# Performance work log

Measured on AMD Instinct MI355X. Metric: run time of the kernel, lower is better.

## Reference

```python
"""Hybrid decoder trunk: DEPTH layers, each a macaron pair of half-step SwiGLU FFNs around a
parallel two-branch token mixer (causal multi-scale pooling + chunked causal spatial gating),
with sandwich RMSNorm around every sub-layer.

Inputs : x (BATCH, SEQ, D_MODEL) float32 plus per-layer parameters stacked on a leading DEPTH axis.
Output : (BATCH, SEQ, D_MODEL).
"""
import jax, jax.numpy as jnp
from jax import lax

D_MODEL = 2048
BATCH = 4
SEQ = 4096
DEPTH = 4

D_FF = 5632
POOL_WINDOWS = (2, 4, 8, 16)
N_POOL_GROUPS = len(POOL_WINDOWS)
POOL_WIDTH = 1024
POOL_GROUP_DIM = POOL_WIDTH // N_POOL_GROUPS
SGU_HEADS = 8
SGU_HEAD_DIM = 128
SGU_WIDTH = SGU_HEADS * SGU_HEAD_DIM
CHUNK = 128
IN_PROJ_WIDTH = POOL_WIDTH + 2 * SGU_WIDTH + 2 * D_MODEL
MACARON_WEIGHT = 0.5
EPS = 1e-6


def rmsnorm(x, g):
    xf = x.astype(jnp.float32)
    var = jnp.mean(xf * xf, axis=-1, keepdims=True)
    return (xf * lax.rsqrt(var + EPS)).astype(x.dtype) * g


def swiglu(h, w_up, w_down):
    gate, up = jnp.split(h @ w_up, 2, axis=-1)
    return (jax.nn.silu(gate) * up) @ w_down


def pool_mixer(p, w_group, scale):
    """Causal multi-scale average pooling minus identity, per-group linear map, per-channel scale.
    p: (B, S, POOL_WIDTH); w_group: (G, C, C); scale: (POOL_WIDTH,)."""
    B, S, _ = p.shape
    maxw = POOL_WINDOWS[-1]
    pf = p.astype(jnp.float32)
    cs = jnp.cumsum(pf, axis=1)
    cs_pad = jnp.pad(cs, ((0, 0), (maxw, 0), (0, 0)))
    pos = jnp.arange(1, S + 1, dtype=jnp.int32)
    outs = []
    for g, w in enumerate(POOL_WINDOWS):
        sl = slice(g * POOL_GROUP_DIM, (g + 1) * POOL_GROUP_DIM)
        prev = cs_pad[:, maxw - w: maxw - w + S, sl]
        cnt = jnp.minimum(pos, w).astype(jnp.float32)[None, :, None]
        outs.append((cs[:, :, sl] - prev) / cnt - pf[:, :, sl])
    d = jnp.stack(outs, axis=2).astype(p.dtype)
    y = jnp.einsum('bsgc,gcd->bsgd', d, w_group)
    return y.reshape(B, S, POOL_WIDTH) * scale


def spatial_gating(u, v, v_gain, w_s, b_s):
    """Chunked causal spatial gating unit: u * (tril(W_s) v + b) within 128-position chunks.
    u, v: (B, S, SGU_WIDTH); w_s: (H, CHUNK, CHUNK); b_s: (H, CHUNK)."""
    B, S, _ = u.shape
    n_chunks = S // CHUNK
    v = rmsnorm(v, v_gain)
    vc = v.reshape(B, n_chunks, CHUNK, SGU_HEADS, SGU_HEAD_DIM)
    w = w_s * jnp.tril(jnp.ones((CHUNK, CHUNK), dtype=w_s.dtype))
    s = jnp.einsum('hts,bnshc->bnthc', w, vc) + b_s.T[None, None, :, :, None]
    return u * s.reshape(B, S, SGU_WIDTH)


def setup_inputs(seed: int = 0) -> dict:
    key = jax.random.key(seed)
    ks = jax.random.split(key, 32)
    L, D = DEPTH, D_MODEL

    def dense(k, shape, fan_in):
        return jax.random.normal(k, shape, jnp.float32) * (fan_in ** -0.5)

    def gain(k, shape):
        return 1.0 + 0.05 * jax.random.normal(k, shape, jnp.float32)

    return {
        "x": jax.random.normal(ks[0], (BATCH, SEQ, D), jnp.float32),
        "g_ffn1_pre": gain(ks[1], (L, D)),
        "w_ffn1_up": dense(ks[2], (L, D, 2 * D_FF), D),
        "w_ffn1_down": dense(ks[3], (L, D_FF, D), D_FF),
        "g_ffn1_post": gain(ks[4], (L, D)),
        "g_mix_pre": gain(ks[5], (L, D)),
        "w_in": dense(ks[6], (L, D, IN_PROJ_WIDTH), D),
        "pool_group_w": dense(ks[7], (L, N_POOL_GROUPS, POOL_GROUP_DIM, POOL_GROUP_DIM), POOL_GROUP_DIM),
        "pool_scale": gain(ks[8], (L, POOL_WIDTH)),
        "w_pool_out": dense(ks[9], (L, POOL_WIDTH, D), POOL_WIDTH),
        "sgu_v_gain": gain(ks[10], (L, SGU_WIDTH)),
        "sgu_w_s": dense(ks[11], (L, SGU_HEADS, CHUNK, CHUNK), CHUNK),
        "sgu_b_s": gain(ks[12], (L, SGU_HEADS, CHUNK)),
        "w_sgu_out": dense(ks[13], (L, SGU_WIDTH, D), SGU_WIDTH),
        "w_out": dense(ks[14], (L, D, D), D),
        "g_mix_post": gain(ks[15], (L, D)),
        "g_ffn2_pre": gain(ks[16], (L, D)),
        "w_ffn2_up": dense(ks[17], (L, D, 2 * D_FF), D),
        "w_ffn2_down": dense(ks[18], (L, D_FF, D), D_FF),
        "g_ffn2_post": gain(ks[19], (L, D)),
    }


def reference(x, g_ffn1_pre, w_ffn1_up, w_ffn1_down, g_ffn1_post, g_mix_pre, w_in,
              pool_group_w, pool_scale, w_pool_out, sgu_v_gain, sgu_w_s, sgu_b_s,
              w_sgu_out, w_out, g_mix_post, g_ffn2_pre, w_ffn2_up, w_ffn2_down, g_ffn2_post):
    splits = (POOL_WIDTH, POOL_WIDTH + SGU_WIDTH, POOL_WIDTH + 2 * SGU_WIDTH,
              POOL_WIDTH + 2 * SGU_WIDTH + D_MODEL)
    for i in range(DEPTH):
        f = swiglu(rmsnorm(x, g_ffn1_pre[i]), w_ffn1_up[i], w_ffn1_down[i])
        x = x + MACARON_WEIGHT * rmsnorm(f, g_ffn1_post[i])

        h = rmsnorm(x, g_mix_pre[i])
        p, u, v, ga, gb = jnp.split(h @ w_in[i], splits, axis=-1)
        y_a = pool_mixer(p, pool_group_w[i], pool_scale[i]) @ w_pool_out[i]
        y_b = spatial_gating(jax.nn.gelu(u), jax.nn.gelu(v), sgu_v_gain[i],
                             sgu_w_s[i], sgu_b_s[i]) @ w_sgu_out[i]
        m = jax.nn.sigmoid(ga) * y_a + jax.nn.sigmoid(gb) * y_b
        x = x + rmsnorm(m @ w_out[i], g_mix_post[i])

        f = swiglu(rmsnorm(x, g_ffn2_pre[i]), w_ffn2_up[i], w_ffn2_down[i])
        x = x + MACARON_WEIGHT * rmsnorm(f, g_ffn2_post[i])
    return x
```

## Files before the change

kernel.hip:

```cpp
#include <hip/hip_runtime.h>
#include <cstdio>
#include <cstdint>

#ifndef MK_ONE_LAUNCH
#define MK_ONE_LAUNCH 1
#endif

namespace pg8 {
#define PG8_LAS __attribute__((address_space(3)))
typedef unsigned short bf16_t;
typedef short bf16x8 __attribute__((ext_vector_type(8)));
typedef float f32x4 __attribute__((ext_vector_type(4)));
typedef float f32x2 __attribute__((ext_vector_type(2)));
typedef unsigned u32x4 __attribute__((ext_vector_type(4)));
typedef unsigned u32x2 __attribute__((ext_vector_type(2)));
constexpr int BM = 256, BK = 64, HALF = 128, HTB = HALF * BK * 2  , STAGE_BYTES = 8 * HTB, NXCD = 8, WGM = 8;

__host__ __device__ __forceinline__ int lds_byte(int r, int c) { const int st = (r >> 4) * 2 + (c >> 5), rr = r & 15, cc = c & 31, ob = rr * 64 + cc * 2; return st * 1024 + (ob ^ (((ob >> 9) & 1) << 5)); }
__host__ __device__ __forceinline__ void stage_rc(int b, int& R, int& C) { const int st = b / 1024, sb = b % 1024, swz = sb ^ (((sb >> 9) & 1) << 5); R = (st >> 1) * 16 + swz / 64; C = (st & 1) * 32 + (swz % 64) / 2; }
__host__ __device__ __forceinline__ int perm32(int rho) { const int n = rho >> 4, i = rho & 15; return 8 * (i >> 2) + 4 * n + (i & 3); }

struct Unit { int pm, pn; };
struct Gemm { const bf16_t* A; const bf16_t* Bt; int M, N, K, lda, ldb, a_pn_koff; };

// ... 92 lines not shown
#pragma unroll
        for (int ai = 0; ai < 2; ++ai)
#pragma unroll
            for (int m = 0; m < 4; ++m) { const size_t off = (size_t)(row0 + ai * HALF + m * 16) * 2048 + col0;
#pragma unroll
                for (int bj = 0; bj < 2; ++bj) { const u32x4 a = *(const u32x4*)(SGA + off + bj * HALF), b = *(const u32x4*)(SGB + off + bj * HALF);
#pragma unroll
                    for (int k = 0; k < 4; ++k) { const float rl = bf_lo(a[k]) * __builtin_amdgcn_rcpf(fmaxf(bf_lo(b[k]), 1e-30f)), rh = bf_hi(a[k]) * __builtin_amdgcn_rcpf(fmaxf(bf_hi(b[k]), 1e-30f));
                        acc[ai][bj][m][k >> 1][(k & 1) * 2] *= rl; acc[ai][bj][m][k >> 1][(k & 1) * 2 + 1] *= rh; } } }
    }
    __device__ __forceinline__ void operator()(const f32x4 (&acc)[2][2][4][2], const Unit& u, int wr, int wc, int fr, int fq) const {
        const int row0 = u.pm * BM + wr * 64 + fr, col0 = u.pn * BM + wc * 32 + 8 * fq;
#pragma unroll
        for (int ai = 0; ai < 2; ++ai)
#pragma unroll
            for (int m = 0; m < 4; ++m) { const size_t off = (size_t)(row0 + ai * HALF + m * 16) * 2048 + col0;
#pragma unroll
                for (int bj = 0; bj < 2; ++bj) { const u32x4 b = *(const u32x4*)(SGB + off + bj * HALF);
                    const f32x4 s0 = {fmaxf(bf_lo(b[0]), 1e-30f), fmaxf(bf_hi(b[0]), 1e-30f), fmaxf(bf_lo(b[1]), 1e-30f), fmaxf(bf_hi(b[1]), 1e-30f)};
                    const f32x4 s1 = {fmaxf(bf_lo(b[2]), 1e-30f), fmaxf(bf_hi(b[2]), 1e-30f), fmaxf(bf_lo(b[3]), 1e-30f), fmaxf(bf_hi(b[3]), 1e-30f)};
                    *(u32x4*)(O + off + bj * HALF) = pack8(acc[ai][bj][m][0] * s0, acc[ai][bj][m][1] * s1); } }
    }
};

template <class Epi, class Sched, bool ALIGN_EPI = false, bool SP2 = false>
__device__ __forceinline__ void gemm_phase(PG8_LAS unsigned char* lds, const Gemm g, const Sched& S, const Epi& E) {
    int tid = threadIdx.x; asm volatile("" : "+v"(tid));
    const int wid = __builtin_amdgcn_readfirstlane(tid >> 6), lane = tid & 63, wr = wid >> 2, wc = wid & 3, fr = lane & 15, fq = lane >> 4;
    const int K = g.K, nt = K / BK;
    unsigned voffA[2], voffB[2];
#pragma unroll
    for (int i = 0; i < 2; ++i) { int R, C; stage_rc(tid * 16 + i * 8192, R, C); const int Rb = Epi::PERM ? ((R & ~31) + perm32(R & 31)) : R;
        voffA[i] = (unsigned)(R * g.lda + C) * 2u; voffB[i] = (unsigned)(Rb * g.ldb + C) * 2u; }
    const size_t kstep = (size_t)(BK * 2);
    const size_t hstepA = (size_t)HALF * g.lda * 2, hstepB = (size_t)HALF * g.ldb * 2;
    const size_t tstepA = 2 * hstepA, tstepB = 2 * hstepB;
    const unsigned ldsw = (unsigned)wid * 1024u;
    const int aoff = lds_byte(wr * 64 + fr, fq * 8), boff = lds_byte(wc * 32 + fr, fq * 8);
#define PG8_SA(b, h) (((b) * 2 + (h)) * HTB)
#define PG8_SB(b, h) ((4 + (b) * 2 + (h)) * HTB)
#define PG8_STAGE(bufoff, gbase, voff) do { _Pragma("unroll") for (int _i = 0; _i < 2; ++_i) \
        __builtin_amdgcn_global_load_lds((const unsigned*)((const char*)(gbase) + (voff)[_i]), (PG8_LAS unsigned*)(lds + (bufoff) + ldsw + _i * 8192), 16, 0, 0); } while (0)
#define PG8_LDA(dst, b, h) do { _Pragma("unroll") for (int m = 0; m < 4; ++m) _Pragma("unroll") for (int k = 0; k < 2; ++k) dst[m][k] = *(const PG8_LAS bf16x8*)(lds + PG8_SA(b, h) + aoff + m * 2048 + k * 1024); } while (0)
#define PG8_LDB(dst, b, h) do { _Pragma("unroll") for (int n = 0; n < 2; ++n) _Pragma("unroll") for (int k = 0; k < 2; ++k) dst[n][k] = *(const PG8_LAS bf16x8*)(lds + PG8_SB(b, h) + boff + n * 2048 + k * 1024); } while (0)
#define PG8_MMA(ai, bj, At, Bt) do { __builtin_amdgcn_s_setprio(1); _Pragma("unroll") for (int m = 0; m < 4; ++m) _Pragma("unroll") for (int n = 0; n < 2; ++n) _Pragma("unroll") for (int k = 0; k < 2; ++k) \
        acc[ai][bj][m][n] = __builtin_amdgcn_mfma_f32_16x16x32_bf16(Bt[n][k], At[m][k], acc[ai][bj][m][n], 0, 0, 0); __builtin_amdgcn_s_setprio(0); } while (0)
#define PG8_WAIT_V(n) asm volatile("s_waitcnt vmcnt(" #n ")" ::: "memory")
#define PG8_WAIT_L(n) asm volatile("s_waitcnt lgkmcnt(" #n ")" ::: "memory")
#define PG8_BAR __builtin_amdgcn_s_barrier()
#define PG8_SCHED __builtin_amdgcn_sched_barrier(0)
#define PG8_UNIT_PTRS(u, pa, pb) do { const char* _a = (const char*)g.A + (size_t)(u).pm * tstepA + (size_t)(u).pn * (size_t)g.a_pn_koff * 2; const char* _b = (const char*)g.Bt + (size_t)(u).pn * tstepB; \
        if (Epi::SWAP && E.swapped(u)) { pa = _b; pb = _a; } else { pa = _a; pb = _b; } } while (0)
    Unit cur, nxt; int ui = 0;
    if (!S.next(0, cur)) return;
    f32x4 acc[2][2][4][2];
#pragma unroll
    for (int a = 0; a < 2; ++a)
#pragma unroll
        for (int b = 0; b < 2; ++b)
#pragma unroll
            for (int m = 0; m < 4; ++m)
#pragma unroll
                for (int n = 0; n < 2; ++n) acc[a][b][m][n] = (f32x4){0.f, 0.f, 0.f, 0.f};
    bf16x8 At[4][2], B0[2][2], B1[2][2];
    const char* cA; const char* cB; PG8_UNIT_PTRS(cur, cA, cB);
    S.a_ready(cur);
    if constexpr (SP2) {
        PG8_STAGE(PG8_SB(0, 0), cB, voffB); PG8_STAGE(PG8_SB(0, 1), cB + hstepB, voffB); PG8_STAGE(PG8_SA(0, 0), cA, voffA); PG8_STAGE(PG8_SA(0, 1), cA + hstepA, voffA);
        if (wr == 1) PG8_BAR;
        PG8_WAIT_V(2); PG8_BAR;
        PG8_STAGE(PG8_SB(1, 0), cB + kstep, voffB); PG8_STAGE(PG8_SA(1, 0), cA + kstep, voffA); PG8_STAGE(PG8_SB(1, 1), cB + hstepB + kstep, voffB);
        PG8_WAIT_V(6); PG8_BAR;
    } else {
        PG8_STAGE(PG8_SB(0, 0), cB, voffB); PG8_STAGE(PG8_SA(0, 0), cA, voffA); PG8_STAGE(PG8_SB(0, 1), cB + hstepB, voffB); PG8_STAGE(PG8_SA(0, 1), cA + hstepA, voffA);
        if (wr == 1) PG8_BAR;
        PG8_WAIT_V(4); PG8_BAR;
        PG8_STAGE(PG8_SB(1, 0), cB + kstep, voffB); PG8_STAGE(PG8_SA(1, 0), cA + kstep, voffA); PG8_STAGE(PG8_SB(1, 1), cB + hstepB + kstep, voffB);
        PG8_WAIT_V(6); PG8_BAR;
    }
    for (;;) {
        const bool has_next = S.next(ui + 1, nxt);
        const char* nA = cA; const char* nB = cB; if (has_next) PG8_UNIT_PTRS(nxt, nA, nB);
        for (int t = 0; t < nt; t += 2) {
            const bool last = (t == nt - 2);
            const char* a1 = cA + (size_t)(t + 1) * kstep;
            const char* a2 = last ? nA : cA + (size_t)(t + 2) * kstep; const char* b2 = last ? nB : cB + (size_t)(t + 2) * kstep;
            const char* a3 = a2 + kstep; const char* b3 = b2 + kstep;
            if (last && has_next) S.a_ready(nxt);
            if constexpr (Epi::MID) { if (t == (nt >> 1)) { int tz = threadIdx.x; asm volatile("" : "+v"(tz)); const int w2 = __builtin_amdgcn_readfirstlane(tz >> 6), l2 = tz & 63; E.mid(acc, cur, w2 >> 2, w2 & 3, l2 & 15, l2 >> 4); } }
            if constexpr (SP2) {
            PG8_LDB(B0, 0, 0); PG8_LDB(B1, 0, 1); PG8_SCHED; PG8_LDA(At, 0, 0); PG8_STAGE(PG8_SA(1, 1), a1 + hstepA, voffA);
            PG8_WAIT_V(8); PG8_WAIT_L(0); PG8_BAR; PG8_MMA(0, 0, At, B0); PG8_MMA(0, 1, At, B1); PG8_BAR; PG8_SCHED;
            PG8_LDA(At, 0, 1); PG8_STAGE(PG8_SB(0, 0), b2, voffB); PG8_STAGE(PG8_SB(0, 1), b2 + hstepB, voffB); PG8_STAGE(PG8_SA(0, 0), a2, voffA);
            PG8_WAIT_V(8); PG8_WAIT_L(0); PG8_BAR; PG8_MMA(1, 0, At, B0); PG8_MMA(1, 1, At, B1); PG8_BAR; PG8_SCHED;
            PG8_LDB(B0, 1, 0); PG8_LDB(B1, 1, 1); PG8_SCHED; PG8_LDA(At, 1, 0); PG8_STAGE(PG8_SA(0, 1), a2 + hstepA, voffA);
            PG8_WAIT_V(8); PG8_WAIT_L(0); PG8_BAR; PG8_MMA(0, 0, At, B0); PG8_MMA(0, 1, At, B1); PG8_BAR; PG8_SCHED;
            PG8_LDA(At, 1, 1); PG8_STAGE(PG8_SB(1, 0), b3, voffB); PG8_STAGE(PG8_SB(1, 1), b3 + hstepB, voffB); PG8_STAGE(PG8_SA(1, 0), a3, voffA);
            PG8_WAIT_V(8); PG8_WAIT_L(0); PG8_BAR; PG8_MMA(1, 0, At, B0); PG8_MMA(1, 1, At, B1); PG8_BAR; PG8_SCHED;
            } else {
            PG8_LDB(B0, 0, 0); PG8_SCHED; PG8_LDA(At, 0, 0); PG8_STAGE(PG8_SA(1, 1), a1 + hstepA, voffA);
            PG8_WAIT_L(8); PG8_BAR; PG8_WAIT_L(0); PG8_MMA(0, 0, At, B0); PG8_BAR; PG8_SCHED;
            PG8_LDB(B1, 0, 1); PG8_STAGE(PG8_SB(0, 0), b2, voffB);
            PG8_BAR; PG8_WAIT_L(0); PG8_MMA(0, 1, At, B1); PG8_BAR;
            PG8_LDA(At, 0, 1); PG8_STAGE(PG8_SA(0, 0), a2, voffA);
            PG8_BAR; PG8_WAIT_L(0); PG8_MMA(1, 0, At, B0); PG8_BAR; PG8_SCHED;
            PG8_STAGE(PG8_SB(0, 1), b2 + hstepB, voffB);
            PG8_WAIT_V(6); PG8_BAR; PG8_MMA(1, 1, At, B1); PG8_BAR;
            PG8_LDB(B0, 1, 0); PG8_SCHED; PG8_LDA(At, 1, 0); PG8_STAGE(PG8_SA(0, 1), a2 + hstepA, voffA);
            PG8_WAIT_L(8); PG8_BAR; PG8_WAIT_L(0); PG8_MMA(0, 0, At, B0); PG8_BAR; PG8_SCHED;
            PG8_LDB(B1, 1, 1); PG8_STAGE(PG8_SB(1, 0), b3, voffB);
            PG8_BAR; PG8_WAIT_L(0); PG8_MMA(0, 1, At, B1); PG8_BAR;
            PG8_LDA(At, 1, 1); PG8_STAGE(PG8_SA(1, 0), a3, voffA);
            PG8_BAR; PG8_WAIT_L(0); PG8_MMA(1, 0, At, B0); PG8_BAR; PG8_SCHED;
            PG8_STAGE(PG8_SB(1, 1), b3 + hstepB, voffB);
            PG8_WAIT_V(6); PG8_BAR; PG8_MMA(1, 1, At, B1); PG8_BAR;
            }
        }
        if constexpr (ALIGN_EPI) { if (wr == 0) PG8_BAR; }
        { int tz = threadIdx.x; asm volatile("" : "+v"(tz)); const int w2 = __builtin_amdgcn_readfirstlane(tz >> 6), l2 = tz & 63; E(acc, cur, w2 >> 2, w2 & 3, l2 & 15, l2 >> 4); }
        S.done(cur);
        if (!has_next) break;
#pragma unroll
        for (int a = 0; a < 2; ++a)
#pragma unroll
            for (int b = 0; b < 2; ++b)
#pragma unroll
                for (int m = 0; m < 4; ++m)
#pragma unroll
                    for (int n = 0; n < 2; ++n) acc[a][b][m][n] = (f32x4){0.f, 0.f, 0.f, 0.f};
        cur = nxt; cA = nA; cB = nB; ++ui;
        if constexpr (ALIGN_EPI) { if (wr == 1) PG8_BAR; }
    }
    PG8_WAIT_V(0);
    if constexpr (!ALIGN_EPI) { if (wr == 0) PG8_BAR; }
    PG8_BAR;
#undef PG8_SA
#undef PG8_SB
#undef PG8_STAGE
#undef PG8_LDA
#undef PG8_LDB
#undef PG8_MMA
#undef PG8_WAIT_V
#undef PG8_WAIT_L
#undef PG8_BAR
#undef PG8_SCHED
#undef PG8_UNIT_PTRS
}
}

constexpr int NWAVES = 8;
constexpr int BATCH = 4, SEQ = 4096, D = 2048, FF = 5632, NUP = 2 * FF, NIN = 7168, PW = 1024, SW = 1024, NL = 4;
constexpr int M = BATCH * SEQ;
constexpr float EPS = 1e-6f;
constexpr int N_PHASES = 1 + 12 * NL;

constexpr size_t MiB = 1u << 20;
constexpr size_t WS_CTL = 0, CTL_ZERO_BYTES = 1 * MiB;
constexpr size_t WS_W = 2 * MiB;
constexpr size_t LW_UP1 = 0, LW_DN1 = 44 * MiB, LW_WIN = 66 * MiB, LW_WG = 94 * MiB, LW_WPS = 94 * MiB + MiB / 2, LW_WO = 102 * MiB + MiB / 2, LW_UP2 = 110 * MiB + MiB / 2, LW_DN2 = 154 * MiB + MiB / 2;
constexpr size_t LW_STRIDE = 176 * MiB + MiB / 2;
static_assert((size_t)NUP * D * 2 == 44 * MiB && (size_t)D * FF * 2 == 22 * MiB && (size_t)NIN * D * 2 == 28 * MiB && (size_t)1024 * 256 * 2 == MiB / 2 && (size_t)D * D * 2 == 8 * MiB, "weight sizes");
constexpr size_t WS_H = WS_W + NL * LW_STRIDE;
constexpr size_t WS_F = WS_H + 64 * MiB;
constexpr size_t WS_R = WS_F + 64 * MiB;
constexpr size_t WS_ACT = WS_R;
constexpr size_t WS_P = WS_R, WS_U = WS_R + 32 * MiB, WS_VT = WS_R + 64 * MiB, WS_DP = WS_R + 96 * MiB, WS_SGA = WS_R + 128 * MiB, WS_SGB = WS_R + 192 * MiB, WS_YZ = WS_R + 256 * MiB, WS_MM = WS_R + 320 * MiB;
constexpr size_t WS_END = WS_R + 384 * MiB;
static_assert((size_t)M * FF * 2 <= 384 * MiB && WS_H == 708 * MiB, "ws map");
constexpr int CW_BAR = 4096;

constexpr int RING_OFF = 0, RING_BYTES = 131072;
constexpr int LDSCTL_OFF = RING_BYTES, MISC_OFF = LDSCTL_OFF + 320;
constexpr int LDS_BYTES = 147456;
static_assert(MISC_OFF + 128 <= LDS_BYTES, "LDS map");

#define GAS __attribute__((address_space(1)))
#define LAS __attribute__((address_space(3)))
typedef unsigned short bf16;
typedef unsigned v4u __attribute__((ext_vector_type(4)));
typedef unsigned v2u __attribute__((ext_vector_type(2)));
typedef float f32x4 __attribute__((ext_vector_type(4)));
typedef short bf16x8 __attribute__((ext_vector_type(8)));
typedef GAS unsigned gu32;
#define RLX_AGENT __ATOMIC_RELAXED, __HIP_MEMORY_SCOPE_AGENT
#define LDS_WAIT() asm volatile("s_waitcnt lgkmcnt(0)" ::: "memory")
#define VM_WAIT() asm volatile("s_waitcnt vmcnt(0)" ::: "memory")
__device__ __forceinline__ unsigned f2bf(float f) { unsigned u = __builtin_bit_cast(unsigned, f); return (u + 0x7fffu + ((u >> 16) & 1u)) >> 16; }
__device__ __forceinline__ unsigned pk2(float lo, float hi) { return f2bf(lo) | (f2bf(hi) << 16); }
__device__ __forceinline__ float bflo(unsigned w) { return __uint_as_float(w << 16); }
__device__ __forceinline__ float bfhi(unsigned w) { return __uint_as_float(w & 0xffff0000u); }

#define XB_TMO      128
#define XB_XCNT(j)  (256  + 64 * (j))
#define XB_XSUB(j)  (1280 + 64 * (j))
#define XB_XGEN(j)  (2304 + 64 * (j))
#define XB_TOP      3328
#define XB_TOPGEN   3392
#define XCD_BAR_WORDS 3456
#define XB_SPIN_CAP (1u << 18)

__device__ __forceinline__ unsigned xb_ld(unsigned* p)              { return __hip_atomic_load(p, __ATOMIC_RELAXED, __HIP_MEMORY_SCOPE_AGENT); }
__device__ __forceinline__ unsigned xb_add(unsigned* p, unsigned v) { return __hip_atomic_fetch_add(p, v, __ATOMIC_RELAXED, __HIP_MEMORY_SCOPE_AGENT); }
__device__ __forceinline__ unsigned xb_xcc_id() { return (unsigned)__builtin_amdgcn_s_getreg((3 << 11) | 20) & 0xFu; }
#define XB_SPIN(cond, bar) do { unsigned _sp = 0; while (cond) { __builtin_amdgcn_s_sleep(1); \
    if ((++_sp & 255u) == 0u) { if (xb_ld(&(bar)[XB_TMO])) break; if (_sp > XB_SPIN_CAP) { atomicAdd(&(bar)[XB_TMO], 1u); break; } } } } while (0)

struct XcdBarrier {
    unsigned* bar; unsigned x;
    volatile LAS unsigned* st;
};
__device__ __forceinline__ XcdBarrier xcd_barrier_post(unsigned* bar, volatile LAS unsigned* st) {
    XcdBarrier b; b.bar = bar; b.x = xb_xcc_id(); b.st = st;
    if (threadIdx.x == 0) (void)xb_add(&bar[XB_XCNT(b.x)], 1u);
    return b;
}
__device__ __forceinline__ void xcd_barrier_complete(unsigned* bar, unsigned x, unsigned& nloc, unsigned& nx) {
    const unsigned G = gridDim.x * gridDim.y * gridDim.z;
    unsigned sum, cnt, mine, sp = 0u;
    for (;;) {
        sum = 0u; cnt = 0u; mine = 0u;
#pragma unroll
        for (unsigned j = 0; j < 16; ++j) { const unsigned c = xb_ld(&bar[XB_XCNT(j)]); sum += c; cnt += (c > 0u) ? 1u : 0u; mine = (j == x) ? c : mine; }
        if (sum == G) break;
        __builtin_amdgcn_s_sleep(1);
        if ((++sp & 255u) == 0u) { if (xb_ld(&bar[XB_TMO])) break; if (sp > XB_SPIN_CAP) { atomicAdd(&bar[XB_TMO], 1u); break; } }
    }
    nloc = mine > 0u ? mine : 1u; nx = cnt > 0u ? cnt : 1u;
}
__device__ __forceinline__ void xcd_barrier(const XcdBarrier& b) {
    asm volatile("s_waitcnt vmcnt(0)" ::: "memory");
    __syncthreads();
    if (threadIdx.x == 0) {
        unsigned* bar = b.bar;
        __builtin_amdgcn_s_waitcnt(0);
        unsigned nloc = b.st[0], nx = b.st[1];
        if (nloc == 0u) { xcd_barrier_complete(bar, b.x, nloc, nx); b.st[0] = nloc; b.st[1] = nx; }
        const unsigned old = xb_add(&bar[XB_XSUB(b.x)], 1u);
        const unsigned gen = old / nloc;
        if (old + 1u == (gen + 1u) * nloc) {
            __builtin_amdgcn_fence(__ATOMIC_RELEASE, "agent");
            asm volatile("s_waitcnt vmcnt(0)" ::: "memory");
            const unsigned og = xb_add(&bar[XB_TOP], 1u);
            const unsigned tg = og / nx;
            if (og + 1u == (tg + 1u) * nx) xb_add(&bar[XB_TOPGEN], 1u);
            else XB_SPIN(xb_ld(&bar[XB_TOPGEN]) == tg, bar);
            __builtin_amdgcn_fence(__ATOMIC_ACQUIRE, "agent");
            xb_add(&bar[XB_XGEN(b.x)], 1u);
            asm volatile("s_waitcnt vmcnt(0)" ::: "memory");
        } else {
            XB_SPIN(xb_ld(&bar[XB_XGEN(b.x)]) == gen, bar);
            __builtin_amdgcn_fence(__ATOMIC_ACQUIRE, "agent");
            asm volatile("s_waitcnt vmcnt(0)" ::: "memory");
        }
    }
    __syncthreads();
}

struct Frame {
    LAS unsigned char* lds;
    volatile LAS unsigned* MISC;
    gu32* ctl;
    int vcu, G;
};
struct Lane { int tid, lane, wave; };
__device__ __forceinline__ Lane opaque_lane() { int t = threadIdx.x; asm volatile("" : "+v"(t)); Lane q; q.tid = t; q.lane = t & 63; q.wave = __builtin_amdgcn_readfirstlane(t >> 6); return q; }
__device__ __forceinline__ float wave_sum(float v) {
#pragma unroll
    for (int o = 1; o < 64; o <<= 1) v += __shfl_xor(v, o);
    return v;
}

__device__ __forceinline__ void p0_transpose_item(const float* W, int Ns, bf16* WT, int dld, int koff, int mode, LAS float* scr, int item, int lane) {
    const int nblk = Ns / 32, kb = item / nblk, nb = item % nblk, k0 = 64 * kb, n0 = 32 * nb;
    const int n0s = mode ? (((n0 >> 7) & 1) * FF + (n0 >> 8) * 128 + (n0 & 127)) : n0;
#pragma unroll 8
    for (int i = 0; i < 32; ++i) { const int kk = 2 * i + (lane >> 5); scr[kk * 33 + (lane & 31)] = W[(size_t)(k0 + kk) * Ns + n0s + (lane & 31)]; }
    LDS_WAIT(); asm volatile("" ::: "memory");
    const int c = lane & 7;
#pragma unroll
    for (int j = 0; j < 4; ++j) { const int n = (lane >> 3) + 8 * j; const LAS float* s = scr + (8 * c) * 33 + n;
        v4u o; o.x = pk2(s[0 * 33], s[1 * 33]); o.y = pk2(s[2 * 33], s[3 * 33]); o.z = pk2(s[4 * 33], s[5 * 33]); o.w = pk2(s[6 * 33], s[7 * 33]);
        *(v4u*)(WT + (size_t)(n0 + n) * dld + koff + k0 + 8 * c) = o; }
    LDS_WAIT(); asm volatile("" ::: "memory");
}

struct Args { const float* in[20]; float* out; unsigned char* ws; int ph_lo, ph_hi; };

__device__ __forceinline__ void p0_prologue(Frame& F, const Args& args) {
    const Lane T = opaque_lane();
    LAS float* scr = (LAS float*)(F.lds + RING_OFF + T.wave * 16384);
    const int gw = F.vcu * NWAVES + T.wave, NGW = F.G * NWAVES;
    constexpr int I_UP = (D / 64) * (NUP / 32), I_DN = (FF / 64) * (D / 32), I_IN = (D / 64) * (NIN / 32), I_G = 4 * (256 / 64) * (256 / 32), I_PO = (PW / 64) * (D / 32), I_SO = I_PO, I_O = (D / 64) * (D / 32);
    constexpr int PER_LAYER = 2 * I_UP + 2 * I_DN + I_IN + I_G + I_PO + I_SO + I_O;
    constexpr int NITEMS = NL * PER_LAYER;
    for (int it = gw; it < NITEMS; it += NGW) {
        const int l = it / PER_LAYER; int r = it % PER_LAYER;
        unsigned char* wl = args.ws + WS_W + (size_t)l * LW_STRIDE;
        if (r < I_UP) { p0_transpose_item(args.in[2] + (size_t)l * D * NUP, NUP, (bf16*)(wl + LW_UP1), D, 0, 1, scr, r, T.lane); continue; } r -= I_UP;
        if (r < I_DN) { p0_transpose_item(args.in[3] + (size_t)l * FF * D, D, (bf16*)(wl + LW_DN1), FF, 0, 0, scr, r, T.lane); continue; } r -= I_DN;
        if (r < I_IN) { p0_transpose_item(args.in[6] + (size_t)l * D * NIN, NIN, (bf16*)(wl + LW_WIN), D, 0, 0, scr, r, T.lane); continue; } r -= I_IN;
        if (r < I_G)  { const int gi = r / (I_G / 4), ri = r % (I_G / 4);
                        p0_transpose_item(args.in[7] + ((size_t)l * 4 + gi) * 65536, 256, (bf16*)(wl + LW_WG) + (size_t)gi * 65536, 256, 0, 0, scr, ri, T.lane); continue; } r -= I_G;
        if (r < I_PO) { p0_transpose_item(args.in[9] + (size_t)l * PW * D, D, (bf16*)(wl + LW_WPS), 2048, 0, 0, scr, r, T.lane); continue; } r -= I_PO;
        if (r < I_SO) { p0_transpose_item(args.in[13] + (size_t)l * SW * D, D, (bf16*)(wl + LW_WPS), 2048, 1024, 0, scr, r, T.lane); continue; } r -= I_SO;
        if (r < I_O)  { p0_transpose_item(args.in[14] + (size_t)l * D * D, D, (bf16*)(wl + LW_WO), D, 0, 0, scr, r, T.lane); continue; } r -= I_O;
        if (r < I_UP) { p0_transpose_item(args.in[17] + (size_t)l * D * NUP, NUP, (bf16*)(wl + LW_UP2), D, 0, 1, scr, r, T.lane); continue; } r -= I_UP;
        p0_transpose_item(args.in[18] + (size_t)l * FF * D, D, (bf16*)(wl + LW_DN2), FF, 0, 0, scr, r, T.lane);
    }
}

__device__ __forceinline__ void norm_phase(Frame& F, const float* xin, float* xout, const bf16* Fb, const float* gpost, float wgt, const float* gnext, bf16* H) {
    const Lane T = opaque_lane();
    const int gw = F.vcu * NWAVES + T.wave, NGW = F.G * NWAVES;
    for (int m = gw; m < M; m += NGW) {
        const f32x4* xr = (const f32x4*)(xin + (size_t)m * D) + T.lane;
        f32x4 x[8];
#pragma unroll
        for (int j = 0; j < 8; ++j) x[j] = xr[64 * j];
        if (Fb) {
            const v2u* fr = (const v2u*)(Fb + (size_t)m * D) + T.lane;
            f32x4 f[8]; float ss = 0.f;
#pragma unroll
            for (int j = 0; j < 8; ++j) { const v2u w = fr[64 * j]; f[j] = (f32x4){bflo(w.x), bfhi(w.x), bflo(w.y), bfhi(w.y)}; ss += (f[j].x * f[j].x + f[j].y * f[j].y) + (f[j].z * f[j].z + f[j].w * f[j].w); }
            const float rs = wgt * __builtin_amdgcn_rsqf(wave_sum(ss) * (1.f / D) + EPS);
            f32x4* xo = (f32x4*)(xout + (size_t)m * D) + T.lane;
#pragma unroll
            for (int j = 0; j < 8; ++j) { const f32x4 g = ((const f32x4*)gpost)[64 * j + T.lane]; x[j] = x[j] + (f[j] * rs) * g; xo[64 * j] = x[j]; }
        }
        if (gnext) {
            float s2 = 0.f;
#pragma unroll
            for (int j = 0; j < 8; ++j) s2 += (x[j].x * x[j].x + x[j].y * x[j].y) + (x[j].z * x[j].z + x[j].w * x[j].w);
            const float rx = __builtin_amdgcn_rsqf(wave_sum(s2) * (1.f / D) + EPS);
            v2u* ho = (v2u*)(H + (size_t)m * D) + T.lane;
#pragma unroll
            for (int j = 0; j < 8; ++j) { const f32x4 g = ((const f32x4*)gnext)[64 * j + T.lane]; const f32x4 v = (x[j] * rx) * g; v2u w; w.x = pg8::cvt_pk_bf16(v.x, v.y); w.y = pg8::cvt_pk_bf16(v.z, v.w); ho[64 * j] = w; }
        }
    }
}

__device__ __forceinline__ void pool_unit(Frame& F, const bf16* P, bf16* DP, int unit) {
    const Lane T = opaque_lane();
    const int cgi = T.tid & 127, tq = T.tid >> 7, c0 = cgi * 8, w = 2 << (cgi >> 5);
    const int ms = unit * 64 + tq * 16, tl0 = ms & (SEQ - 1);
    float S[8];
#pragma unroll
    for (int k = 0; k < 8; ++k) S[k] = 0.f;
    for (int j = 1; j < w; ++j) if (tl0 - j >= 0) { const v4u q = *(const v4u*)(P + (size_t)(ms - j) * PW + c0);
#pragma unroll
        for (int k = 0; k < 4; ++k) { S[2 * k] += bflo(q[k]); S[2 * k + 1] += bfhi(q[k]); } }
    for (int i = 0; i < 16; ++i) {
        const v4u q = *(const v4u*)(P + (size_t)(ms + i) * PW + c0);
        float cur[8];
#pragma unroll
        for (int k = 0; k < 4; ++k) { cur[2 * k] = bflo(q[k]); cur[2 * k + 1] = bfhi(q[k]); }
        const int cnt = (tl0 + i + 1) < w ? (tl0 + i + 1) : w; const float inv = 1.0f / (float)cnt;
        float d[8];
#pragma unroll
        for (int k = 0; k < 8; ++k) { S[k] += cur[k]; d[k] = S[k] * inv - cur[k]; }
        v4u o; o.x = pg8::cvt_pk_bf16(d[0], d[1]); o.y = pg8::cvt_pk_bf16(d[2], d[3]); o.z = pg8::cvt_pk_bf16(d[4], d[5]); o.w = pg8::cvt_pk_bf16(d[6], d[7]);
        *(v4u*)(DP + (size_t)(ms + i) * PW + c0) = o;
        if (tl0 + i - w + 1 >= 0) { const v4u r = *(const v4u*)(P + (size_t)(ms + i - w + 1) * PW + c0);
#pragma unroll
            for (int k = 0; k < 4; ++k) { S[2 * k] -= bflo(r[k]); S[2 * k + 1] -= bfhi(r[k]); } }
    }
}

constexpr int SGU_WP = 0, SGU_PITCH = 272, SGU_RSTD = 128 * SGU_PITCH, SGU_RED = SGU_RSTD + 512;
__device__ __forceinline__ void sgu_unit(Frame& F, const bf16* VT, const bf16* U, bf16* YZ, const float* Ws, const float* bs, const float* gain, int unit) {
    const Lane T = opaque_lane();
    const int hg = unit & 1, cn = unit >> 1, m0 = cn * 128;
    LAS unsigned char* L = F.lds + RING_OFF;
    LAS float* rstd = (LAS float*)(L + SGU_RSTD); LAS float* red = (LAS float*)(L + SGU_RED);
    { const int tg = T.tid & 15, cg = T.tid >> 4;
      float ss[8];
#pragma unroll
      for (int k = 0; k < 8; ++k) ss[k] = 0.f;
      const bf16* vt = VT + (size_t)(cg * 32) * M + m0 + 8 * tg;
#pragma unroll 8
      for (int c = 0; c < 32; ++c) { const v4u q = *(const v4u*)(vt + (size_t)c * M);
#pragma unroll
          for (int k = 0; k < 4; ++k) { const float lo = bflo(q[k]), hi = bfhi(q[k]); ss[2 * k] += lo * lo; ss[2 * k + 1] += hi * hi; } }
#pragma unroll
      for (int k = 0; k < 8; ++k) { ss[k] += __shfl_xor(ss[k], 16); ss[k] += __shfl_xor(ss[k], 32); }
      if (T.lane < 16) {
#pragma unroll
          for (int k = 0; k < 8; ++k) red[T.wave * 128 + 8 * tg + k] = ss[k]; }
      __syncthreads();
      if (T.tid < 128) { float s = 0.f;
#pragma unroll
          for (int wv = 0; wv < 8; ++wv) s += red[wv * 128 + T.tid];
          rstd[T.tid] = __builtin_amdgcn_rsqf(s * (1.f / SW) + EPS); }
      __syncthreads();
    }
    const int fr = T.lane & 15, fq = T.lane >> 4;
    for (int hh = 0; hh < 4; ++hh) {
        const int h = hg * 4 + hh;
        { const float* Wh = Ws + (size_t)h * 16384; const int t = T.tid >> 2, sb = (T.tid & 3) * 32;
#pragma unroll
          for (int q = 0; q < 4; ++q) { const int s0 = sb + 8 * q;
              const f32x4 w0 = *(const f32x4*)(Wh + t * 128 + s0), w1 = *(const f32x4*)(Wh + t * 128 + s0 + 4);
              const f32x4 r0 = *(const LAS f32x4*)(rstd + s0), r1 = *(const LAS f32x4*)(rstd + s0 + 4);
              float v[8];
#pragma unroll
              for (int j = 0; j < 4; ++j) { v[j] = (s0 + j <= t) ? w0[j] * r0[j] : 0.f; v[4 + j] = (s0 + 4 + j <= t) ? w1[j] * r1[j] : 0.f; }
              v4u o; o.x = pg8::cvt_pk_bf16(v[0], v[1]); o.y = pg8::cvt_pk_bf16(v[2], v[3]); o.z = pg8::cvt_pk_bf16(v[4], v[5]); o.w = pg8::cvt_pk_bf16(v[6], v[7]);
              *(LAS v4u*)(L + SGU_WP + t * SGU_PITCH + s0 * 2) = o; } }
        __syncthreads();
        const int cbase = h * 128 + 16 * T.wave;
        bf16x8 xf[4];
#pragma unroll
        for (int ks = 0; ks < 4; ++ks) xf[ks] = *(const bf16x8*)(VT + (size_t)(cbase + fr) * M + m0 + ks * 32 + 8 * fq);
        f32x4 acc[8];
#pragma unroll
        for (int jt = 0; jt < 8; ++jt) { acc[jt] = (f32x4){0.f, 0.f, 0.f, 0.f};
#pragma unroll
            for (int ks = 0; ks < 4; ++ks) if (32 * ks <= 16 * jt + 15) { const bf16x8 yf = *(const LAS bf16x8*)(L + SGU_WP + (16 * jt + fr) * SGU_PITCH + (ks * 32 + 8 * fq) * 2);
                acc[jt] = __builtin_amdgcn_mfma_f32_16x16x32_bf16(xf[ks], yf, acc[jt], 0, 0, 0); } }
        const int c4 = cbase + 4 * fq; const f32x4 g4 = *(const f32x4*)(gain + c4);
#pragma unroll
        for (int jt = 0; jt < 8; ++jt) { const int t = 16 * jt + fr; const size_t m = (size_t)(m0 + t);
            const float bias = bs[h * 128 + t]; const v2u uu = *(const v2u*)(U + m * SW + c4);
            const float z0 = bflo(uu.x) * (acc[jt][0] * g4[0] + bias), z1 = bfhi(uu.x) * (acc[jt][1] * g4[1] + bias), z2 = bflo(uu.y) * (acc[jt][2] * g4[2] + bias), z3 = bfhi(uu.y) * (acc[jt][3] * g4[3] + bias);
            v2u o; o.x = pg8::cvt_pk_bf16(z0, z1); o.y = pg8::cvt_pk_bf16(z2, z3);
            *(v2u*)(YZ + m * 2048 + 1024 + c4) = o; }
        __syncthreads();
    }
}

#ifndef PG8_SP2
#define PG8_SP2 true
#endif
#ifndef PG8_ALIGN
#define PG8_ALIGN true
#endif

__global__ void __launch_bounds__(NWAVES * 64, 2) mk_fwd(Args args) {
    extern __shared__ __attribute__((aligned(16))) unsigned char lds[];
    Frame F;
    F.lds = (LAS unsigned char*)lds;
    F.MISC = (volatile LAS unsigned*)(F.lds + MISC_OFF);
    F.G = gridDim.x; { const int bx = blockIdx.x; F.vcu = (F.G % 8 == 0) ? (bx % 8) * (F.G / 8) + bx / 8 : bx; }
    unsigned char* ws = args.ws;
    F.ctl = (gu32*)(ws + WS_CTL);
    for (int u = threadIdx.x; u < (LDS_BYTES - LDSCTL_OFF) / 4; u += NWAVES * 64) ((LAS unsigned*)(F.lds + LDSCTL_OFF))[u] = 0u;
    __syncthreads();
    const int lo = args.ph_lo, hi = args.ph_hi;
    XcdBarrier bar; bar.bar = (unsigned*)(F.ctl + CW_BAR); bar.x = 0; bar.st = nullptr;
    if (hi - lo > 1) bar = xcd_barrier_post((unsigned*)(F.ctl + CW_BAR), F.MISC + 8);
#define IN(k) (lo <= (k) && (k) < hi)
#define SEAM(k) do { if (IN(k) && IN((k) + 1)) xcd_barrier(bar); } while (0)

    bf16* const Hb = (bf16*)(ws + WS_H); bf16* const Fb = (bf16*)(ws + WS_F); bf16* const ACT = (bf16*)(ws + WS_ACT);
    bf16* const Pb = (bf16*)(ws + WS_P); bf16* const Ub = (bf16*)(ws + WS_U); bf16* const VT = (bf16*)(ws + WS_VT); bf16* const DP = (bf16*)(ws + WS_DP);
    bf16* const SGA = (bf16*)(ws + WS_SGA); bf16* const SGB = (bf16*)(ws + WS_SGB); bf16* const YZ = (bf16*)(ws + WS_YZ); bf16* const MM = (bf16*)(ws + WS_MM);

    if (IN(0)) { p0_prologue(F, args); norm_phase(F, args.in[0], nullptr, nullptr, nullptr, 0.f, args.in[1], Hb); }
    SEAM(0);

    for (int s = 0; s < 2 * NL; ++s) {
        const int l = s >> 1, second = s & 1, pb = 1 + 12 * l + (second ? 9 : 0);
        unsigned char* wl = ws + WS_W + (size_t)l * LW_STRIDE;
        if (IN(pb)) {
            pg8::Gemm g{Hb, (const bf16*)(wl + (second ? LW_UP2 : LW_UP1)), M, NUP, D, D, D, 0}; pg8::StaticOrder S; S.init(M, NUP, F.G, (int)blockIdx.x);
            pg8::EpiSwiGLU E{ACT, FF};
            pg8::gemm_phase<pg8::EpiSwiGLU, pg8::StaticOrder, PG8_ALIGN, PG8_SP2>(F.lds + RING_OFF, g, S, E);
        }
        SEAM(pb);
        if (IN(pb + 1)) {
            pg8::Gemm g{ACT, (const bf16*)(wl + (second ? LW_DN2 : LW_DN1)), M, D, FF, FF, FF, 0}; pg8::StaticOrder S; S.init(M, D, F.G, (int)blockIdx.x);
            pg8::EpiBf16S E{Fb, D, nullptr};
            pg8::gemm_phase<pg8::EpiBf16S, pg8::StaticOrder, PG8_ALIGN, PG8_SP2>(F.lds + RING_OFF, g, S, E);
        }
        SEAM(pb + 1);
        if (IN(pb + 2)) {
            const float* xin = (s == 0) ? args.in[0] : args.out;
            const float* gpost = (second ? args.in[19] : args.in[4]) + (size_t)l * D;
            const float* gnext = second ? (l + 1 < NL ? args.in[1] + (size_t)(l + 1) * D : nullptr) : args.in[5] + (size_t)l * D;
            norm_phase(F, xin, args.out, Fb, gpost, 0.5f, gnext, Hb);
        }
        SEAM(pb + 2);
        if (!second) {
            if (IN(pb + 3)) {
                pg8::Gemm g{Hb, (const bf16*)(wl + LW_WIN), M, NIN, D, D, D, 0}; pg8::StaticOrder S; S.init(M, NIN, F.G, (int)blockIdx.x);
                pg8::EpiInProj E{Pb, Ub, VT, SGA, SGB, M};
                pg8::gemm_phase<pg8::EpiInProj, pg8::StaticOrder, PG8_ALIGN, PG8_SP2>(F.lds + RING_OFF, g, S, E);
            }
            SEAM(pb + 3);
            if (IN(pb + 4)) {
                for (int u = F.vcu; u < M / 64; u += F.G) pool_unit(F, Pb, DP, u);
                for (int u = F.vcu; u < 2 * (M / 128); u += F.G)
                    sgu_unit(F, VT, Ub, YZ, args.in[11] + (size_t)l * 8 * 16384, args.in[12] + (size_t)l * 8 * 128, args.in[10] + (size_t)l * SW, u);
            }
            SEAM(pb + 4);
            if (IN(pb + 5)) {
                pg8::Gemm g{DP, (const bf16*)(wl + LW_WG), M, PW, 256, PW, 256, 256}; pg8::StaticOrder S; S.init(M, PW, F.G, (int)blockIdx.x);
                pg8::EpiBf16S E{YZ, 2048, args.in[8] + (size_t)l * PW};
                pg8::gemm_phase<pg8::EpiBf16S, pg8::StaticOrder, PG8_ALIGN, PG8_SP2>(F.lds + RING_OFF, g, S, E);
            }
            SEAM(pb + 5);
            if (IN(pb + 6)) {
                pg8::Gemm g{YZ, (const bf16*)(wl + LW_WPS), M, D, 2048, 2048, 2048, 0}; pg8::StaticOrder S; S.init(M, D, F.G, (int)blockIdx.x);
                pg8::EpiGate E{SGA, SGB, MM};
                pg8::gemm_phase<pg8::EpiGate, pg8::StaticOrder, PG8_ALIGN, PG8_SP2>(F.lds + RING_OFF, g, S, E);
            }
            SEAM(pb + 6);
            if (IN(pb + 7)) {
                pg8::Gemm g{MM, (const bf16*)(wl + LW_WO), M, D, D, D, D, 0}; pg8::StaticOrder S; S.init(M, D, F.G, (int)blockIdx.x);
                pg8::EpiBf16S E{Fb, D, nullptr};
                pg8::gemm_phase<pg8::EpiBf16S, pg8::StaticOrder, PG8_ALIGN, PG8_SP2>(F.lds + RING_OFF, g, S, E);
            }
            SEAM(pb + 7);
            if (IN(pb + 8)) norm_phase(F, args.out, args.out, Fb, args.in[15] + (size_t)l * D, 1.0f, args.in[16] + (size_t)l * D, Hb);
            SEAM(pb + 8);
        }
    }
#undef IN
#undef SEAM
}

extern "C" void kernel_launch(void* const* d_in, const int* in_sizes, int n_in, void* d_out, int out_size, void* d_ws, size_t ws_size, hipStream_t stream) {
    static int grid = 0;
    if (grid == 0) {
        if (n_in != 20 || in_sizes[0] != M * D || out_size != M * D || ws_size < WS_END) { fprintf(stderr, "kernel_launch: shape/workspace mismatch: n_in %d in0 %d out %d ws %zu (need %zu)\n", n_in, n_in > 0 ? in_sizes[0] : -1, out_size, ws_size, (size_t)WS_END); grid = -1; return; }
        int dev = 0, cus = 0, per_cu = 0;
        if (hipGetDevice(&dev) != hipSuccess || hipDeviceGetAttribute(&cus, hipDeviceAttributeMultiprocessorCount, dev) != hipSuccess) { fprintf(stderr, "kernel_launch: device query failed\n"); grid = -1; return; }
        if (hipFuncSetAttribute((const void*)mk_fwd, hipFuncAttributeMaxDynamicSharedMemorySize, LDS_BYTES) != hipSuccess) { fprintf(stderr, "kernel_launch: hipFuncSetAttribute failed\n"); grid = -1; return; }
        if (hipOccupancyMaxActiveBlocksPerMultiprocessor(&per_cu, (const void*)mk_fwd, NWAVES * 64, LDS_BYTES) != hipSuccess || per_cu < 1) { fprintf(stderr, "kernel_launch: occupancy query reports %d workgroups per CU\n", per_cu); per_cu = 1; }
        (void)hipGetLastError();
        grid = cus;
    }
    if (grid < 0) return;
    if (hipMemsetAsync((char*)d_ws + WS_CTL, 0, CTL_ZERO_BYTES, stream) != hipSuccess) { fprintf(stderr, "kernel_launch: memset failed\n"); return; }
    Args a{};
    for (int i = 0; i < 20; ++i) a.in[i] = (const float*)d_in[i];
    a.out = (float*)d_out; a.ws = (unsigned char*)d_ws;
#if MK_ONE_LAUNCH
    a.ph_lo = 0; a.ph_hi = N_PHASES;
    hipLaunchKernelGGL(mk_fwd, dim3(grid), dim3(NWAVES * 64), LDS_BYTES, stream, a);
#else
    for (int p = 0; p < N_PHASES; ++p) { a.ph_lo = p; a.ph_hi = p + 1; hipLaunchKernelGGL(mk_fwd, dim3(grid), dim3(NWAVES * 64), LDS_BYTES, stream, a); }
#endif
    const hipError_t le = hipPeekAtLastError();
    if (le != hipSuccess) fprintf(stderr, "kernel_launch: launch failed: %s\n", hipGetErrorName(le));
}
```

Baseline: 11.89 ms.

## Fold pool group matmul and scale into pooled output projection weights

Precomputes, once per call, the product of the per-group pool matrices (scaled per channel) with the pool output projection, using a small GEMM phase in the prologue that writes into the combined projection weight. The pooled differences are then written straight into the YZ buffer and consumed by the combined projection GEMM. This removes one per-layer GEMM phase and one grid barrier per layer. In exchange it adds a weight-folding GEMM at startup and a second bf16 rounding of the fused weights, which may shift numerics slightly.

```diff
diff --git a/kernel.hip b/kernel.hip
--- a/kernel.hip
+++ b/kernel.hip
@@ -268,7 +268,7 @@
 constexpr int BATCH = 4, SEQ = 4096, D = 2048, FF = 5632, NUP = 2 * FF, NIN = 7168, PW = 1024, SW = 1024, NL = 4;
 constexpr int M = BATCH * SEQ;
 constexpr float EPS = 1e-6f;
-constexpr int N_PHASES = 1 + 12 * NL;
+constexpr int N_PHASES = 2 + 11 * NL;
 
 constexpr size_t MiB = 1u << 20;
 constexpr size_t WS_CTL = 0, CTL_ZERO_BYTES = 1 * MiB;
@@ -282,6 +282,7 @@
 constexpr size_t WS_ACT = WS_R;
 constexpr size_t WS_P = WS_R, WS_U = WS_R + 32 * MiB, WS_VT = WS_R + 64 * MiB, WS_DP = WS_R + 96 * MiB, WS_SGA = WS_R + 128 * MiB, WS_SGB = WS_R + 192 * MiB, WS_YZ = WS_R + 256 * MiB, WS_MM = WS_R + 320 * MiB;
 constexpr size_t WS_END = WS_R + 384 * MiB;
+constexpr size_t WS_TPO = WS_R, WS_TGS = WS_R + 16 * MiB;
 static_assert((size_t)M * FF * 2 <= 384 * MiB && WS_H == 708 * MiB, "ws map");
 constexpr int CW_BAR = 4096;
 
@@ -406,7 +407,7 @@
     const Lane T = opaque_lane();
     LAS float* scr = (LAS float*)(F.lds + RING_OFF + T.wave * 16384);
     const int gw = F.vcu * NWAVES + T.wave, NGW = F.G * NWAVES;
-    constexpr int I_UP = (D / 64) * (NUP / 32), I_DN = (FF / 64) * (D / 32), I_IN = (D / 64) * (NIN / 32), I_G = 4 * (256 / 64) * (256 / 32), I_PO = (PW / 64) * (D / 32), I_SO = I_PO, I_O = (D / 64) * (D / 32);
+    constexpr int I_UP = (D / 64) * (NUP / 32), I_DN = (FF / 64) * (D / 32), I_IN = (D / 64) * (NIN / 32), I_G = 4 * 256 * 256 / 2048, I_PO = (PW / 64) * (D / 32), I_SO = I_PO, I_O = (D / 64) * (D / 32);
     constexpr int PER_LAYER = 2 * I_UP + 2 * I_DN + I_IN + I_G + I_PO + I_SO + I_O;
     constexpr int NITEMS = NL * PER_LAYER;
     for (int it = gw; it < NITEMS; it += NGW) {
@@ -415,9 +416,13 @@
         if (r < I_UP) { p0_transpose_item(args.in[2] + (size_t)l * D * NUP, NUP, (bf16*)(wl + LW_UP1), D, 0, 1, scr, r, T.lane); continue; } r -= I_UP;
         if (r < I_DN) { p0_transpose_item(args.in[3] + (size_t)l * FF * D, D, (bf16*)(wl + LW_DN1), FF, 0, 0, scr, r, T.lane); continue; } r -= I_DN;
         if (r < I_IN) { p0_transpose_item(args.in[6] + (size_t)l * D * NIN, NIN, (bf16*)(wl + LW_WIN), D, 0, 0, scr, r, T.lane); continue; } r -= I_IN;
-        if (r < I_G)  { const int gi = r / (I_G / 4), ri = r % (I_G / 4);
-                        p0_transpose_item(args.in[7] + ((size_t)l * 4 + gi) * 65536, 256, (bf16*)(wl + LW_WG) + (size_t)gi * 65536, 256, 0, 0, scr, ri, T.lane); continue; } r -= I_G;
-        if (r < I_PO) { p0_transpose_item(args.in[9] + (size_t)l * PW * D, D, (bf16*)(wl + LW_WPS), 2048, 0, 0, scr, r, T.lane); continue; } r -= I_PO;
+        if (r < I_G)  {
+                        const float* src = args.in[7] + (size_t)l * 262144 + (size_t)r * 2048; const float* sc = args.in[8] + (size_t)l * PW + (r >> 5) * 256 + 4 * T.lane;
+                        bf16* dst = (bf16*)(args.ws + WS_TGS + (size_t)l * (MiB / 2)) + (size_t)r * 2048; const f32x4 sv = *(const f32x4*)sc;
+#pragma unroll
+                        for (int p = 0; p < 8; ++p) { const f32x4 v = *(const f32x4*)(src + p * 256 + 4 * T.lane) * sv; v2u o; o.x = pk2(v.x, v.y); o.y = pk2(v.z, v.w); *(v2u*)(dst + p * 256 + 4 * T.lane) = o; }
+                        continue; } r -= I_G;
+        if (r < I_PO) { p0_transpose_item(args.in[9] + (size_t)l * PW * D, D, (bf16*)(args.ws + WS_TPO + (size_t)l * 4 * MiB), 1024, 0, 0, scr, r, T.lane); continue; } r -= I_PO;
         if (r < I_SO) { p0_transpose_item(args.in[13] + (size_t)l * SW * D, D, (bf16*)(wl + LW_WPS), 2048, 1024, 0, scr, r, T.lane); continue; } r -= I_SO;
         if (r < I_O)  { p0_transpose_item(args.in[14] + (size_t)l * D * D, D, (bf16*)(wl + LW_WO), D, 0, 0, scr, r, T.lane); continue; } r -= I_O;
         if (r < I_UP) { p0_transpose_item(args.in[17] + (size_t)l * D * NUP, NUP, (bf16*)(wl + LW_UP2), D, 0, 1, scr, r, T.lane); continue; } r -= I_UP;
@@ -475,7 +480,7 @@
 #pragma unroll
         for (int k = 0; k < 8; ++k) { S[k] += cur[k]; d[k] = S[k] * inv - cur[k]; }
         v4u o; o.x = pg8::cvt_pk_bf16(d[0], d[1]); o.y = pg8::cvt_pk_bf16(d[2], d[3]); o.z = pg8::cvt_pk_bf16(d[4], d[5]); o.w = pg8::cvt_pk_bf16(d[6], d[7]);
-        *(v4u*)(DP + (size_t)(ms + i) * PW + c0) = o;
+        *(v4u*)(DP + (size_t)(ms + i) * 2048 + c0) = o;
         if (tl0 + i - w + 1 >= 0) { const v4u r = *(const v4u*)(P + (size_t)(ms + i - w + 1) * PW + c0);
 #pragma unroll
             for (int k = 0; k < 4; ++k) { S[2 * k] -= bflo(r[k]); S[2 * k + 1] -= bfhi(r[k]); } }
@@ -568,14 +573,23 @@
 #define SEAM(k) do { if (IN(k) && IN((k) + 1)) xcd_barrier(bar); } while (0)
 
     bf16* const Hb = (bf16*)(ws + WS_H); bf16* const Fb = (bf16*)(ws + WS_F); bf16* const ACT = (bf16*)(ws + WS_ACT);
-    bf16* const Pb = (bf16*)(ws + WS_P); bf16* const Ub = (bf16*)(ws + WS_U); bf16* const VT = (bf16*)(ws + WS_VT); bf16* const DP = (bf16*)(ws + WS_DP);
+    bf16* const Pb = (bf16*)(ws + WS_P); bf16* const Ub = (bf16*)(ws + WS_U); bf16* const VT = (bf16*)(ws + WS_VT);
     bf16* const SGA = (bf16*)(ws + WS_SGA); bf16* const SGB = (bf16*)(ws + WS_SGB); bf16* const YZ = (bf16*)(ws + WS_YZ); bf16* const MM = (bf16*)(ws + WS_MM);
 
     if (IN(0)) { p0_prologue(F, args); norm_phase(F, args.in[0], nullptr, nullptr, nullptr, 0.f, args.in[1], Hb); }
     SEAM(0);
+    if (IN(1)) {
+        const int fl = (int)blockIdx.x >> 5;
+        if (fl < NL) {
+            pg8::Gemm g{(const bf16*)(ws + WS_TPO + (size_t)fl * 4 * MiB), (const bf16*)(ws + WS_TGS + (size_t)fl * (MiB / 2)), D, PW, 256, PW, 256, 256}; pg8::StaticOrder S; S.init(D, PW, 32, (int)blockIdx.x & 31);
+            pg8::EpiBf16S E{(bf16*)(ws + WS_W + (size_t)fl * LW_STRIDE + LW_WPS), 2048, nullptr};
+            pg8::gemm_phase<pg8::EpiBf16S, pg8::StaticOrder, PG8_ALIGN, PG8_SP2>(F.lds + RING_OFF, g, S, E);
+        }
+    }
+    SEAM(1);
 
     for (int s = 0; s < 2 * NL; ++s) {
-        const int l = s >> 1, second = s & 1, pb = 1 + 12 * l + (second ? 9 : 0);
+        const int l = s >> 1, second = s & 1, pb = 2 + 11 * l + (second ? 8 : 0);
         unsigned char* wl = ws + WS_W + (size_t)l * LW_STRIDE;
         if (IN(pb)) {
             pg8::Gemm g{Hb, (const bf16*)(wl + (second ? LW_UP2 : LW_UP1)), M, NUP, D, D, D, 0}; pg8::StaticOrder S; S.init(M, NUP, F.G, (int)blockIdx.x);
@@ -604,31 +618,25 @@
             }
             SEAM(pb + 3);
             if (IN(pb + 4)) {
-                for (int u = F.vcu; u < M / 64; u += F.G) pool_unit(F, Pb, DP, u);
+                for (int u = F.vcu; u < M / 64; u += F.G) pool_unit(F, Pb, YZ, u);
                 for (int u = F.vcu; u < 2 * (M / 128); u += F.G)
                     sgu_unit(F, VT, Ub, YZ, args.in[11] + (size_t)l * 8 * 16384, args.in[12] + (size_t)l * 8 * 128, args.in[10] + (size_t)l * SW, u);
             }
             SEAM(pb + 4);
             if (IN(pb + 5)) {
-                pg8::Gemm g{DP, (const bf16*)(wl + LW_WG), M, PW, 256, PW, 256, 256}; pg8::StaticOrder S; S.init(M, PW, F.G, (int)blockIdx.x);
-                pg8::EpiBf16S E{YZ, 2048, args.in[8] + (size_t)l * PW};
-                pg8::gemm_phase<pg8::EpiBf16S, pg8::StaticOrder, PG8_ALIGN, PG8_SP2>(F.lds + RING_OFF, g, S, E);
-            }
-            SEAM(pb + 5);
-            if (IN(pb + 6)) {
                 pg8::Gemm g{YZ, (const bf16*)(wl + LW_WPS), M, D, 2048, 2048, 2048, 0}; pg8::StaticOrder S; S.init(M, D, F.G, (int)blockIdx.x);
                 pg8::EpiGate E{SGA, SGB, MM};
                 pg8::gemm_phase<pg8::EpiGate, pg8::StaticOrder, PG8_ALIGN, PG8_SP2>(F.lds + RING_OFF, g, S, E);
             }
-            SEAM(pb + 6);
-            if (IN(pb + 7)) {
+            SEAM(pb + 5);
+            if (IN(pb + 6)) {
                 pg8::Gemm g{MM, (const bf16*)(wl + LW_WO), M, D, D, D, D, 0}; pg8::StaticOrder S; S.init(M, D, F.G, (int)blockIdx.x);
                 pg8::EpiBf16S E{Fb, D, nullptr};
                 pg8::gemm_phase<pg8::EpiBf16S, pg8::StaticOrder, PG8_ALIGN, PG8_SP2>(F.lds + RING_OFF, g, S, E);
             }
+            SEAM(pb + 6);
+            if (IN(pb + 7)) norm_phase(F, args.out, args.out, Fb, args.in[15] + (size_t)l * D, 1.0f, args.in[16] + (size_t)l * D, Hb);
             SEAM(pb + 7);
-            if (IN(pb + 8)) norm_phase(F, args.out, args.out, Fb, args.in[15] + (size_t)l * D, 1.0f, args.in[16] + (size_t)l * D, Hb);
-            SEAM(pb + 8);
         }
     }
 #undef IN
```

Result: no change. 11.83 ms (-0.5%).
